# Performance work log

Hardware: AMD Instinct MI355X
Metric: run time of the kernel (lower is better)

The kernel has to match this reference:

```python
"""Two layers of a bidirectional hybrid encoder trunk with parallel gated token mixers.

Each layer (sandwich RMSNorm + adaLN conditioning on every sub-layer):
  1. half-step SwiGLU FFN (macaron, residual weight 1/2)
  2. parallel token mixing: one combined input projection whose columns are
     partitioned into four mixers plus four per-channel branch gates:
       A  multi-head latent attention (low-rank q / kv, decoupled rotary key)
       B  Conformer convolution module (GLU -> depthwise conv 31 -> LayerNorm -> swish -> pointwise)
       C  multi-scale centred mean pooling (windows 2/4/8/16) minus identity, per-group linear, per-channel scale
       D  FNet: real part of the 2-D DFT over (positions, group channels), then a linear map
     each branch is mapped to D_MODEL, merged by sigmoid gates, then one output projection
  3. half-step SwiGLU FFN (macaron, residual weight 1/2)

Inputs: x (BATCH, SEQ, D_MODEL) f32, c (BATCH, D_MODEL) f32, stacked per-layer weights.
Output: (BATCH, SEQ, D_MODEL).
"""
import jax, jax.numpy as jnp
from jax import lax

D_MODEL = 1024
BATCH = 4
SEQ = 8192
DEPTH = 2

D_FF = 2816
FFN_HALF = 0.5
N_HEADS = 8
Q_LORA = 352
KV_LORA = 128
QK_NOPE = 64
QK_ROPE = 32
V_HEAD = 64
ROPE_THETA = 10000.0
Q_BLOCK = 128
CONV_CH = 256
CONV_WIDTH = 31
POOL_WINDOWS = (2, 4, 8, 16)
POOL_GROUPS = 4
POOL_GC = 128
FNET_GROUPS = 4
FNET_GC = 128
N_BRANCH = 4
W_A = Q_LORA + KV_LORA + QK_ROPE
W_B = 2 * CONV_CH
W_C = POOL_GROUPS * POOL_GC
W_D = FNET_GROUPS * FNET_GC
W_MIX = W_A + W_B + W_C + W_D
W_IN = W_MIX + N_BRANCH * D_MODEL
N_SUB = 3
N_MOD = 3 * N_SUB
EPS = 1e-6


def rmsnorm(x, g):
    x32 = x.astype(jnp.float32)
    y = x32 * lax.rsqrt(jnp.mean(x32 * x32, axis=-1, keepdims=True) + EPS)
    return (y * g.astype(jnp.float32)).astype(x.dtype)


def layernorm(x, g, b):
    x32 = x.astype(jnp.float32)
    mu = jnp.mean(x32, axis=-1, keepdims=True)
    xc = x32 - mu
    y = xc * lax.rsqrt(jnp.mean(xc * xc, axis=-1, keepdims=True) + EPS)
    return (y * g.astype(jnp.float32) + b.astype(jnp.float32)).astype(x.dtype)


def modulate(h, shift, scale):
    return h * (1 + scale[:, None, :]) + shift[:, None, :]


def swiglu(h, w_in, w_out):
    gu = h @ w_in
    g, u = jnp.split(gu, 2, axis=-1)
    return (jax.nn.silu(g) * u) @ w_out


def rope_tables(seq, dim):
    pos = jnp.arange(seq, dtype=jnp.float32)
    inv = ROPE_THETA ** (-jnp.arange(0, dim, 2, dtype=jnp.float32) / dim)
    ang = pos[:, None] * inv[None, :]
    return jnp.cos(ang), jnp.sin(ang)


def apply_rope(x, cos, sin):
    x1, x2 = jnp.split(x, 2, axis=-1)
    c = cos.astype(x.dtype)
    s = sin.astype(x.dtype)
    return jnp.concatenate([x1 * c - x2 * s, x1 * s + x2 * c], axis=-1)


def dense_attention(q, k, v):
    B, S, H, Dq = q.shape
    nb = S // Q_BLOCK
    qb = q.reshape(B, nb, Q_BLOCK, H, Dq).transpose(1, 0, 2, 3, 4)
    sm_scale = Dq ** -0.5

    def one_block(qblk):
        s = jnp.einsum('bqhd,bkhd->bhqk', qblk, k).astype(jnp.float32) * sm_scale
        p = jax.nn.softmax(s, axis=-1).astype(v.dtype)
        return jnp.einsum('bhqk,bkhd->bqhd', p, v)

    o = lax.map(one_block, qb)
    return o.transpose(1, 0, 2, 3, 4).reshape(B, S, H, v.shape[-1])


def mla_mixer(za, q_norm_g, w_uq, kv_norm_g, w_ukv, w_a):
    B, S, _ = za.shape
    cq = za[..., :Q_LORA]
    ckv = za[..., Q_LORA:Q_LORA + KV_LORA]
    kr = za[..., Q_LORA + KV_LORA:]
    cos, sin = rope_tables(S, QK_ROPE)
    q = (rmsnorm(cq, q_norm_g) @ w_uq).reshape(B, S, N_HEADS, QK_NOPE + QK_ROPE)
    q_nope, q_rope = q[..., :QK_NOPE], q[..., QK_NOPE:]
    q_rope = apply_rope(q_rope, cos[:, None, :], sin[:, None, :])
    kv = (rmsnorm(ckv, kv_norm_g) @ w_ukv).reshape(B, S, N_HEADS, QK_NOPE + V_HEAD)
    k_nope, v = kv[..., :QK_NOPE], kv[..., QK_NOPE:]
    k_rope = apply_rope(kr, cos, sin)
    k_rope = jnp.broadcast_to(k_rope[:, :, None, :], (B, S, N_HEADS, QK_ROPE))
    qf = jnp.concatenate([q_nope, q_rope], axis=-1)
    kf = jnp.concatenate([k_nope, k_rope], axis=-1)
    o = dense_attention(qf, kf, v).reshape(B, S, N_HEADS * V_HEAD)
    return o @ w_a


def conv_mixer(zb, conv_w, conv_b, ln_g, ln_b, w_b):
    a, gt = jnp.split(zb, 2, axis=-1)
    u = a * jax.nn.sigmoid(gt)
    pad = CONV_WIDTH // 2
    y = lax.conv_general_dilated(
        u, conv_w[:, None, :].astype(u.dtype), window_strides=(1,), padding=[(pad, pad)],
        dimension_numbers=('NWC', 'WIO', 'NWC'), feature_group_count=CONV_CH) + conv_b
    y = jax.nn.silu(layernorm(y, ln_g, ln_b))
    return y @ w_b


def pool_mixer(zc, pool_w, pool_scale, w_c):
    B, S, _ = zc.shape
    ug = zc.reshape(B, S, POOL_GROUPS, POOL_GC)
    cs = jnp.cumsum(ug.astype(jnp.float32), axis=1)
    cs = jnp.pad(cs, ((0, 0), (1, 0), (0, 0), (0, 0)))
    t = jnp.arange(S)
    means = []
    for g, w in enumerate(POOL_WINDOWS):
        lo = w // 2
        hi = w - 1 - lo
        start = jnp.clip(t - lo, 0, S)
        end = jnp.clip(t + hi + 1, 0, S)
        win = cs[:, end, g] - cs[:, start, g]
        cnt = (end - start).astype(jnp.float32)[None, :, None]
        means.append(win / cnt)
    mean = jnp.stack(means, axis=2)
    d = (mean - ug.astype(jnp.float32)).astype(zc.dtype)
    y = jnp.einsum('bsgc,gcd->bsgd', d, pool_w).reshape(B, S, W_C) * pool_scale
    return y @ w_c


def fourier_mixer(zd, w_d):
    B, S, _ = zd.shape
    v = zd.astype(jnp.float32).reshape(B, S, FNET_GROUPS, FNET_GC)
    f = jnp.fft.fft2(v, axes=(1, 3), norm='ortho').real
    return f.astype(zd.dtype).reshape(B, S, W_D) @ w_d


def token_mixer(h, w_in, q_norm_g, w_uq, kv_norm_g, w_ukv, w_a, conv_w, conv_b,
                conv_ln_g, conv_ln_b, w_b, pool_w, pool_scale, w_c, w_d, w_out):
    B, S, D = h.shape
    z = h @ w_in
    za = z[..., :W_A]
    zb = z[..., W_A:W_A + W_B]
    zc = z[..., W_A + W_B:W_A + W_B + W_C]
    zd = z[..., W_A + W_B + W_C:W_MIX]
    gates = jax.nn.sigmoid(z[..., W_MIX:]).reshape(B, S, N_BRANCH, D)
    y_a = mla_mixer(za, q_norm_g, w_uq, kv_norm_g, w_ukv, w_a)
    y_b = conv_mixer(zb, conv_w, conv_b, conv_ln_g, conv_ln_b, w_b)
    y_c = pool_mixer(zc, pool_w, pool_scale, w_c)
    y_d = fourier_mixer(zd, w_d)
    merged = (gates[:, :, 0] * y_a + gates[:, :, 1] * y_b
              + gates[:, :, 2] * y_c + gates[:, :, 3] * y_d)
    return merged @ w_out


def setup_inputs(seed: int = 0) -> dict:
    key = jax.random.key(seed)
    ks = jax.random.split(key, 32)
    f32 = jnp.float32
    L, D = DEPTH, D_MODEL

    def nrm(k, shape, scale):
        return jax.random.normal(k, shape, f32) * scale

    return {
        "x": nrm(ks[0], (BATCH, SEQ, D), 1.0),
        "c": nrm(ks[1], (BATCH, D), 1.0),
        "ada_w": nrm(ks[2], (L, D, N_MOD * D), 0.5 * D ** -0.5),
        "ada_b": nrm(ks[3], (L, N_MOD * D), 0.02),
        "norm_g": 1.0 + nrm(ks[4], (L, 2 * N_SUB, D), 0.02),
        "ffn1_w_in": nrm(ks[5], (L, D, 2 * D_FF), D ** -0.5),
        "ffn1_w_out": nrm(ks[6], (L, D_FF, D), D_FF ** -0.5),
        "ffn2_w_in": nrm(ks[7], (L, D, 2 * D_FF), D ** -0.5),
        "ffn2_w_out": nrm(ks[8], (L, D_FF, D), D_FF ** -0.5),
        "w_in": nrm(ks[9], (L, D, W_IN), D ** -0.5),
        "q_norm_g": 1.0 + nrm(ks[10], (L, Q_LORA), 0.02),
        "w_uq": nrm(ks[11], (L, Q_LORA, N_HEADS * (QK_NOPE + QK_ROPE)), Q_LORA ** -0.5),
        "kv_norm_g": 1.0 + nrm(ks[12], (L, KV_LORA), 0.02),
        "w_ukv": nrm(ks[13], (L, KV_LORA, N_HEADS * (QK_NOPE + V_HEAD)), KV_LORA ** -0.5),
        "w_a": nrm(ks[14], (L, N_HEADS * V_HEAD, D), (N_HEADS * V_HEAD) ** -0.5),
        "conv_w": nrm(ks[15], (L, CONV_WIDTH, CONV_CH), CONV_WIDTH ** -0.5),
        "conv_b": nrm(ks[16], (L, CONV_CH), 0.02),
        "conv_ln_g": 1.0 + nrm(ks[17], (L, CONV_CH), 0.02),
        "conv_ln_b": nrm(ks[18], (L, CONV_CH), 0.02),
        "w_b": nrm(ks[19], (L, CONV_CH, D), CONV_CH ** -0.5),
        "pool_w": nrm(ks[20], (L, POOL_GROUPS, POOL_GC, POOL_GC), POOL_GC ** -0.5),
        "pool_scale": 1.0 + nrm(ks[21], (L, W_C), 0.1),
        "w_c": nrm(ks[22], (L, W_C, D), W_C ** -0.5),
        "w_d": nrm(ks[23], (L, W_D, D), W_D ** -0.5),
        "w_out": nrm(ks[24], (L, D, D), D ** -0.5),
    }


def reference(x, c, ada_w, ada_b, norm_g, ffn1_w_in, ffn1_w_out, ffn2_w_in, ffn2_w_out,
              w_in, q_norm_g, w_uq, kv_norm_g, w_ukv, w_a, conv_w, conv_b, conv_ln_g,
              conv_ln_b, w_b, pool_w, pool_scale, w_c, w_d, w_out):
    B = x.shape[0]
    c_act = jax.nn.silu(c)
    for l in range(DEPTH):
        mod = (c_act @ ada_w[l] + ada_b[l]).reshape(B, N_MOD, D_MODEL)
        h = modulate(rmsnorm(x, norm_g[l, 0]), mod[:, 0], mod[:, 1])
        y = rmsnorm(swiglu(h, ffn1_w_in[l], ffn1_w_out[l]), norm_g[l, 1])
        x = x + FFN_HALF * mod[:, 2][:, None, :] * y
        h = modulate(rmsnorm(x, norm_g[l, 2]), mod[:, 3], mod[:, 4])
        y = token_mixer(h, w_in[l], q_norm_g[l], w_uq[l], kv_norm_g[l], w_ukv[l], w_a[l],
                        conv_w[l], conv_b[l], conv_ln_g[l], conv_ln_b[l], w_b[l],
                        pool_w[l], pool_scale[l], w_c[l], w_d[l], w_out[l])
        x = x + mod[:, 5][:, None, :] * rmsnorm(y, norm_g[l, 3])
        h = modulate(rmsnorm(x, norm_g[l, 4]), mod[:, 6], mod[:, 7])
        y = rmsnorm(swiglu(h, ffn2_w_in[l], ffn2_w_out[l]), norm_g[l, 5])
        x = x + FFN_HALF * mod[:, 8][:, None, :] * y
    return x
```

## Files before the change

### kernel.hip

```cpp
#include <hip/hip_runtime.h>
#include <hip/hip_cooperative_groups.h>
#include <cstdio>
#include <cstdint>
namespace cg = cooperative_groups;
#ifndef DBG_MASK
#define DBG_MASK 0
#endif
namespace pg8 {
#define PG8_LAS __attribute__((address_space(3)))
typedef unsigned short bf16_t;
typedef short bf16x8 __attribute__((ext_vector_type(8)));
typedef float f32x4 __attribute__((ext_vector_type(4)));
typedef unsigned u32x4 __attribute__((ext_vector_type(4)));
constexpr int BM = 256, BK = 64, HALF = 128, HTB = HALF * BK * 2  , STAGE_BYTES = 8 * HTB, NXCD = 8, WGM = 8;

__host__ __device__ __forceinline__ int lds_byte(int r, int c) { const int st = (r >> 4) * 2 + (c >> 5), rr = r & 15, cc = c & 31, ob = rr * 64 + cc * 2; return st * 1024 + (ob ^ (((ob >> 9) & 1) << 5)); }
__host__ __device__ __forceinline__ void stage_rc(int b, int& R, int& C) { const int st = b / 1024, sb = b % 1024, swz = sb ^ (((sb >> 9) & 1) << 5); R = (st >> 1) * 16 + swz / 64; C = (st & 1) * 32 + (swz % 64) / 2; }
__host__ __device__ __forceinline__ int perm32(int rho) { const int n = rho >> 4, i = rho & 15; return 8 * (i >> 2) + 4 * n + (i & 3); }

struct Unit { int pm, pn; };
struct Gemm { const bf16_t* A; const bf16_t* Bt; int M, N, K; };

struct StaticOrder {
    int nM, nN, nwg, G, c;
// ... 324 lines not shown
typedef unsigned v4u __attribute__((ext_vector_type(4)));
typedef unsigned v2u __attribute__((ext_vector_type(2)));
typedef float f32x4 __attribute__((ext_vector_type(4)));
typedef float f32x16 __attribute__((ext_vector_type(16)));
typedef short bf16x8 __attribute__((ext_vector_type(8)));
typedef short s16x4 __attribute__((ext_vector_type(4)));
using pg8::pk2; using pg8::bflo; using pg8::bfhi; using pg8::sigm;

constexpr int NWAVES = 8, NTHR = 512;
constexpr int DM = 1024, BATCH = 4, SEQ = 8192, T = BATCH * SEQ, DEPTH = 2, DFF = 2816;
constexpr int QL = 352, QLP = 384, KVL = 128, WIN = 6144, NMOD = 9;
constexpr float EPS = 1e-6f;
constexpr float C2 = 0.10206207261596577f * 1.4426950408889634f;
constexpr int LDS_BYTES = 131072 + 1024;

constexpr size_t MiB = 1u << 20;
constexpr size_t WS_MOD = 0;
constexpr size_t WS_COS = 512 * 1024, WS_SIN = 1 * MiB;
constexpr size_t WS_TW = 1536 * 1024;
constexpr size_t WS_WDFTC = 1792 * 1024;
constexpr size_t WS_WFFTA = 2 * MiB;
constexpr size_t WS_W64 = 2 * MiB + 256 * 1024;
constexpr size_t WS_W = 4 * MiB;
constexpr size_t W_FFN_IN = 0, W_FFN_OUT = 11 * MiB, W_FFN_STRIDE = 16 * MiB + 512 * 1024;
constexpr size_t W_MIXIN = 33 * MiB;
constexpr size_t W_UQ = 45 * MiB;
constexpr size_t W_UKV = 45 * MiB + 640 * 1024;
constexpr size_t W_A = 46 * MiB, W_B = 47 * MiB, W_C = 47 * MiB + 512 * 1024, W_D = 48 * MiB + 512 * 1024, W_OUT = 49 * MiB + 512 * 1024;
constexpr size_t WS_H = 56 * MiB;
constexpr size_t WS_O = 120 * MiB, WS_YB = 152 * MiB, WS_DP = 168 * MiB, WS_F = 200 * MiB;
constexpr size_t WS_TMP = 232 * MiB;
constexpr size_t WS_ACT = WS_TMP, WS_Y = 408 * MiB;
constexpr size_t WS_ZA = 232 * MiB, WS_U = 264 * MiB, WS_ZC = 280 * MiB, WS_ZD = 312 * MiB, WS_CQN = 344 * MiB, WS_CKVN = 368 * MiB, WS_KR = 376 * MiB;
constexpr size_t WS_Q = 380 * MiB, WS_KN = 428 * MiB, WS_VT = 460 * MiB;
constexpr size_t WS_ZT = 232 * MiB, WS_YP = 296 * MiB, WS_GATES = 232 * MiB;
constexpr size_t WS_END = 512 * MiB;

struct Args { const float* in[25]; float* out; unsigned char* ws; };

struct Ctx { int tid, lane, wave, G, bid; LAS unsigned char* lds; };

DI float wave_sum(float v) {
#pragma unroll
    for (int o = 1; o < 64; o <<= 1) v += __shfl_xor(v, o);
    return v;
}
DI void sincos_turns(double turns, float& sn, float& cs) {
    const double r = turns - __builtin_rint(turns);
    const double x = r * 6.283185307179586476925287, x2 = x * x;
    double ts = x, tc = 1.0, s = x, c = 1.0;
#pragma unroll 1
    for (int k = 1; k <= 14; ++k) { tc = -tc * x2 / (double)((2 * k - 1) * (2 * k)); c += tc; ts = -ts * x2 / (double)((2 * k) * (2 * k + 1)); s += ts; }
    sn = (float)s; cs = (float)c;
}

DI void transpose_item(const float* W, int Kreal, int N, bf16* WT, int Kpad, int mode, LAS float* scr, int item, int lane) {
    const int nblk = N / 32, kb = item / nblk, nb = item % nblk, k0 = 64 * kb, n0 = 32 * nb;
#pragma unroll 8
    for (int i = 0; i < 32; ++i) { const int kk = 2 * i + (lane >> 5); scr[kk * 33 + (lane & 31)] = (k0 + kk < Kreal) ? W[(size_t)(k0 + kk) * N + n0 + (lane & 31)] : 0.f; }
    asm volatile("s_waitcnt lgkmcnt(0)" ::: "memory");
    int r0;
    if (mode == 1) { const int half = N / 2; const int j = n0 >= half ? n0 - half : n0; r0 = (j >> 7) * 256 + (n0 >= half ? 128 : 0) + (j & 127); }
    else if (mode == 2) { if (n0 >= 512 && n0 < 1024) { const int j = (n0 - 512) & 255, gt = (n0 - 512) >> 8; r0 = 512 + (j >> 7) * 256 + gt * 128 + (j & 127); } else r0 = n0; }
    else if (mode == 3) { const int hd = n0 >> 7, c = n0 & 127; r0 = (c >= 64 ? 512 : 0) + hd * 64 + (c & 63); }
    else r0 = n0;
    const int c = lane & 7;
#pragma unroll
    for (int j = 0; j < 4; ++j) { const int n = (lane >> 3) + 8 * j; const LAS float* s = scr + (8 * c) * 33 + n;
        v4u o; o.x = pk2(s[0 * 33], s[1 * 33]); o.y = pk2(s[2 * 33], s[3 * 33]); o.z = pk2(s[4 * 33], s[5 * 33]); o.w = pk2(s[6 * 33], s[7 * 33]);
        *(v4u*)(WT + (size_t)(r0 + n) * Kpad + k0 + 8 * c) = o; }
    asm volatile("s_waitcnt lgkmcnt(0)" ::: "memory");
}

DI void convert_weights(const Ctx& F0, const Args& a, int l) {
    Ctx F = F0; asm volatile("" : "+v"(F.tid), "+v"(F.lane));
    LAS float* scr = (LAS float*)(F.lds + F.wave * 16384);
    bf16* Wb = (bf16*)(a.ws + WS_W);
    const int gw = F.bid * NWAVES + F.wave, NGW = F.G * NWAVES;
    constexpr int I_FI = 16 * 176, I_FO = 44 * 32, I_MI = 16 * 192, I_UQ = 6 * 24, I_UKV = 2 * 32, I_A = 8 * 32, I_B = 4 * 32, I_D = 8 * 32, I_O = 16 * 32;
    constexpr int NITEMS = 2 * I_FI + 2 * I_FO + I_MI + I_UQ + I_UKV + I_A + I_B + I_D + I_O;
    for (int it = gw; it < NITEMS; it += NGW) {
        int r = it;
        if (r < I_FI) { transpose_item(a.in[5] + (size_t)l * DM * 2 * DFF, DM, 2 * DFF, Wb + (W_FFN_IN) / 2, DM, 1, scr, r, F.lane); continue; } r -= I_FI;
        if (r < I_FI) { transpose_item(a.in[7] + (size_t)l * DM * 2 * DFF, DM, 2 * DFF, Wb + (W_FFN_STRIDE + W_FFN_IN) / 2, DM, 1, scr, r, F.lane); continue; } r -= I_FI;
        if (r < I_FO) { transpose_item(a.in[6] + (size_t)l * DFF * DM, DFF, DM, Wb + (W_FFN_OUT) / 2, DFF, 0, scr, r, F.lane); continue; } r -= I_FO;
        if (r < I_FO) { transpose_item(a.in[8] + (size_t)l * DFF * DM, DFF, DM, Wb + (W_FFN_STRIDE + W_FFN_OUT) / 2, DFF, 0, scr, r, F.lane); continue; } r -= I_FO;
        if (r < I_MI) { transpose_item(a.in[9] + (size_t)l * DM * WIN, DM, WIN, Wb + W_MIXIN / 2, DM, 2, scr, r, F.lane); continue; } r -= I_MI;
        if (r < I_UQ) { transpose_item(a.in[11] + (size_t)l * QL * 768, QL, 768, Wb + W_UQ / 2, QLP, 0, scr, r, F.lane); continue; } r -= I_UQ;
        if (r < I_UKV) { transpose_item(a.in[13] + (size_t)l * KVL * 1024, KVL, 1024, Wb + W_UKV / 2, KVL, 3, scr, r, F.lane); continue; } r -= I_UKV;
        if (r < I_A) { transpose_item(a.in[14] + (size_t)l * 512 * DM, 512, DM, Wb + W_A / 2, 512, 0, scr, r, F.lane); continue; } r -= I_A;
        if (r < I_B) { transpose_item(a.in[19] + (size_t)l * 256 * DM, 256, DM, Wb + W_B / 2, 256, 0, scr, r, F.lane); continue; } r -= I_B;
        if (r < I_D) { transpose_item(a.in[23] + (size_t)l * 512 * DM, 512, DM, Wb + W_D / 2, 512, 0, scr, r, F.lane); continue; } r -= I_D;
        transpose_item(a.in[24] + (size_t)l * DM * DM, DM, DM, Wb + W_OUT / 2, DM, 0, scr, r, F.lane);
    }
    const float* pw = a.in[20] + (size_t)l * 4 * 128 * 128; const float* ps = a.in[21] + (size_t)l * 512; const float* wc = a.in[22] + (size_t)l * 512 * DM;
    bf16* WcT = Wb + W_C / 2;
    for (int o = F.bid * NTHR + F.tid; o < 512 * DM; o += F.G * NTHR) {
        const int n = o & 1023, k = o >> 10, g = k >> 7;
        const float* pr = pw + (size_t)k * 128; const float* sc = ps + g * 128; const float* wr = wc + (size_t)(g * 128) * DM + n;
        float acc = 0.f;
#pragma unroll 4
        for (int d = 0; d < 128; ++d) acc += pr[d] * sc[d] * wr[(size_t)d * DM];
        WcT[(size_t)n * 512 + k] = (bf16)(pk2(acc, 0.f) & 0xffffu);
    }
}

DI void build_tables(const Ctx& F, const Args& a) {
    const int gt = F.bid * NTHR + F.tid, NT_ = F.G * NTHR;
    float* cosT = (float*)(a.ws + WS_COS); float* sinT = (float*)(a.ws + WS_SIN);
    for (int o = gt; o < SEQ * 16; o += NT_) { const int s = o >> 4, i = o & 15;
        const float inv = __builtin_amdgcn_exp2f(-(float)i * (13.287712379549449f / 16.0f));
        const float ang = (float)s * inv; float sn, cs; sincos_turns((double)ang * 0.15915494309189533577, sn, cs); cosT[o] = cs; sinT[o] = sn; }
    float* tw = (float*)(a.ws + WS_TW);
    for (int o = gt; o < 8192; o += NT_) { float sn, cs; sincos_turns((double)o / 8192.0, sn, cs); tw[2 * o] = cs; tw[2 * o + 1] = sn; }
    bf16* wdc = (bf16*)(a.ws + WS_WDFTC);
    for (int o = gt; o < 256 * 128; o += NT_) { const int m = o >> 7, c = o & 127, ri = m >> 7, kc = m & 127; float sn, cs; sincos_turns((double)((kc * c) & 127) / 128.0, sn, cs);
        const float v = (ri == 0 ? cs : -sn) * 0.08838834764831845f; wdc[o] = (bf16)(pk2(v, 0.f) & 0xffffu); }
    bf16* wfa = (bf16*)(a.ws + WS_WFFTA);
    for (int o = gt; o < 256 * 256; o += NT_) { const int m = o >> 8, k = o & 255, rp = m >> 7, k1 = m & 127, ri = k >> 7, s1 = k & 127; float sn, cs; sincos_turns((double)((k1 * s1) & 127) / 128.0, sn, cs);
        const float v = (rp == ri ? cs : (rp == 0 ? sn : -sn)) * 0.08838834764831845f; wfa[o] = (bf16)(pk2(v, 0.f) & 0xffffu); }
    bf16* w64 = (bf16*)(a.ws + WS_W64);
    for (int o = gt; o < 256 * 128; o += NT_) { const int m = o >> 7, k = o & 127, ri = k >> 6, s2 = k & 63; float sn, cs; sincos_turns((double)((m * s2) & 63) / 64.0, sn, cs);
        const float v = m < 64 ? (ri == 0 ? cs : sn) * 0.125f : 0.f; w64[o] = (bf16)(pk2(v, 0.f) & 0xffffu); }
}

DI void compute_mod(const Ctx& F, const Args& a) {
    LAS float* sc = (LAS float*)F.lds;
    LAS float* part = (LAS float*)(F.lds + 16384);
    const float* c = a.in[1];
    for (int i = F.tid; i < 4 * DM; i += NTHR) { const float v = c[i]; sc[i] = v * sigm(v); }
    __syncthreads();
    float* mod = (float*)(a.ws + WS_MOD);
    for (int it = F.bid; it < DEPTH * 144; it += F.G) {
        const int l = it / 144, j0 = (it % 144) * 64, j = j0 + F.lane;
        const float* w = a.in[2] + (size_t)l * DM * (NMOD * DM) + j;
        float a0 = 0.f, a1 = 0.f, a2 = 0.f, a3 = 0.f;
        const int kb = F.wave * 128;
#pragma unroll 4
        for (int k = 0; k < 128; ++k) { const float wv = w[(size_t)(kb + k) * (NMOD * DM)]; a0 += sc[kb + k] * wv; a1 += sc[1024 + kb + k] * wv; a2 += sc[2048 + kb + k] * wv; a3 += sc[3072 + kb + k] * wv; }
        part[(F.wave * 4 + 0) * 64 + F.lane] = a0; part[(F.wave * 4 + 1) * 64 + F.lane] = a1; part[(F.wave * 4 + 2) * 64 + F.lane] = a2; part[(F.wave * 4 + 3) * 64 + F.lane] = a3;
        __syncthreads();
        if (F.wave < 4) { float s = a.in[3][(size_t)l * NMOD * DM + j];
#pragma unroll
            for (int w8 = 0; w8 < 8; ++w8) s += part[(w8 * 4 + F.wave) * 64 + F.lane];
            mod[((size_t)l * 4 + F.wave) * (NMOD * DM) + j] = s; }
        __syncthreads();
    }
}

DI void rowwise(const Ctx& F0, const float* xin, const bf16* y, float ymul, const float* gate, const float* gy, float* xout,
                const float* gn, const float* shift, const float* scale, bf16* H, bool has_y, bool has_next) {
    Ctx F = F0; asm volatile("" : "+v"(F.tid), "+v"(F.lane));
    const int gw = F.bid * NWAVES + F.wave, NGW = F.G * NWAVES;
    for (int r = gw; r < T; r += NGW) {
        const int b = r >> 13; const size_t ro = (size_t)r * DM;
        f32x4 x[4];
#pragma unroll
        for (int j = 0; j < 4; ++j) x[j] = *(const f32x4*)(xin + ro + 4 * F.lane + 256 * j);
        if (has_y) {
            f32x4 yv[4]; float ss = 0.f;
#pragma unroll
            for (int j = 0; j < 4; ++j) { const v2u w = *(const v2u*)(y + ro + 4 * F.lane + 256 * j); yv[j] = (f32x4){bflo(w.x), bfhi(w.x), bflo(w.y), bfhi(w.y)};
                ss += (yv[j][0] * yv[j][0] + yv[j][1] * yv[j][1]) + (yv[j][2] * yv[j][2] + yv[j][3] * yv[j][3]); }
            const float ry = __builtin_amdgcn_rsqf(wave_sum(ss) * (1.0f / DM) + EPS) * ymul;
#pragma unroll
            for (int j = 0; j < 4; ++j) { const int c = 4 * F.lane + 256 * j; const f32x4 gt = *(const f32x4*)(gate + (size_t)b * (NMOD * DM) + c), gg = *(const f32x4*)(gy + c);
                x[j] += gt * (yv[j] * ry * gg); }
        }
#pragma unroll
        for (int j = 0; j < 4; ++j) *(f32x4*)(xout + ro + 4 * F.lane + 256 * j) = x[j];
        if (has_next) {
            float ss = 0.f;
#pragma unroll
            for (int j = 0; j < 4; ++j) ss += (x[j][0] * x[j][0] + x[j][1] * x[j][1]) + (x[j][2] * x[j][2] + x[j][3] * x[j][3]);
            const float rx = __builtin_amdgcn_rsqf(wave_sum(ss) * (1.0f / DM) + EPS);
#pragma unroll
            for (int j = 0; j < 4; ++j) { const int c = 4 * F.lane + 256 * j;
                const f32x4 gg = *(const f32x4*)(gn + c), sh = *(const f32x4*)(shift + (size_t)b * (NMOD * DM) + c), sc = *(const f32x4*)(scale + (size_t)b * (NMOD * DM) + c);
                const f32x4 h = (x[j] * rx * gg) * (sc + 1.0f) + sh;
                v2u w; w.x = pk2(h[0], h[1]); w.y = pk2(h[2], h[3]); *(v2u*)(H + ro + c) = w; }
        }
    }
}

DI void mixer_pre(const Ctx& F0, const Args& a, int l) {
    Ctx F = F0; asm volatile("" : "+v"(F.tid), "+v"(F.lane));
    const bf16* ZA = (const bf16*)(a.ws + WS_ZA); const bf16* U = (const bf16*)(a.ws + WS_U); const bf16* ZC = (const bf16*)(a.ws + WS_ZC);
    bf16* cqn = (bf16*)(a.ws + WS_CQN); bf16* ckvn = (bf16*)(a.ws + WS_CKVN); bf16* kr = (bf16*)(a.ws + WS_KR);
    bf16* yb = (bf16*)(a.ws + WS_YB); bf16* dp = (bf16*)(a.ws + WS_DP);
    const float* cosT = (const float*)(a.ws + WS_COS); const float* sinT = (const float*)(a.ws + WS_SIN);
    const float* qg = a.in[10] + (size_t)l * QL; const float* kvg = a.in[12] + (size_t)l * KVL;
    const int gw = F.bid * NWAVES + F.wave, NGW = F.G * NWAVES; const int lane = F.lane;
    for (int r = gw; r < T; r += NGW) {
        const int s = r & 8191;
        const v4u w = *(const v4u*)(ZA + (size_t)r * 512 + lane * 8);
        float f[8] = {bflo(w.x), bfhi(w.x), bflo(w.y), bfhi(w.y), bflo(w.z), bfhi(w.z), bflo(w.w), bfhi(w.w)};
        float ss = 0.f;
#pragma unroll
        for (int j = 0; j < 8; ++j) ss += f[j] * f[j];
        const float ssq = wave_sum(lane < 44 ? ss : 0.f), sskv = wave_sum((lane >= 44 && lane < 60) ? ss : 0.f);
        const float rq = __builtin_amdgcn_rsqf(ssq * (1.0f / QL) + EPS), rkv = __builtin_amdgcn_rsqf(sskv * (1.0f / KVL) + EPS);
        float oth[8];
#pragma unroll
        for (int j = 0; j < 8; ++j) oth[j] = __shfl_xor(f[j], 2);
        if (lane < 44) { const f32x4 g0 = *(const f32x4*)(qg + lane * 8), g1 = *(const f32x4*)(qg + lane * 8 + 4);
            v4u o; o.x = pk2(f[0] * rq * g0[0], f[1] * rq * g0[1]); o.y = pk2(f[2] * rq * g0[2], f[3] * rq * g0[3]); o.z = pk2(f[4] * rq * g1[0], f[5] * rq * g1[1]); o.w = pk2(f[6] * rq * g1[2], f[7] * rq * g1[3]);
            *(v4u*)(cqn + (size_t)r * QLP + lane * 8) = o;
        } else if (lane < 60) { const int c0 = (lane - 44) * 8; const f32x4 g0 = *(const f32x4*)(kvg + c0), g1 = *(const f32x4*)(kvg + c0 + 4);
            v4u o; o.x = pk2(f[0] * rkv * g0[0], f[1] * rkv * g0[1]); o.y = pk2(f[2] * rkv * g0[2], f[3] * rkv * g0[3]); o.z = pk2(f[4] * rkv * g1[0], f[5] * rkv * g1[1]); o.w = pk2(f[6] * rkv * g1[2], f[7] * rkv * g1[3]);
            *(v4u*)(ckvn + (size_t)r * KVL + c0) = o;
            if (lane < 48) { const v4u z = {0u, 0u, 0u, 0u}; *(v4u*)(cqn + (size_t)r * QLP + QL + (lane - 44) * 8) = z; }
        } else { const int hi2 = (lane >= 62), i0 = ((lane - 60) & 1) * 8;
            const f32x4 c0 = *(const f32x4*)(cosT + s * 16 + i0), c1 = *(const f32x4*)(cosT + s * 16 + i0 + 4), s0 = *(const f32x4*)(sinT + s * 16 + i0), s1 = *(const f32x4*)(sinT + s * 16 + i0 + 4);
            float o8[8];
#pragma unroll
            for (int j = 0; j < 8; ++j) { const float cc = j < 4 ? c0[j & 3] : c1[j & 3], sn = j < 4 ? s0[j & 3] : s1[j & 3];
                o8[j] = hi2 ? (oth[j] * sn + f[j] * cc) : (f[j] * cc - oth[j] * sn); }
            v4u o; o.x = pk2(o8[0], o8[1]); o.y = pk2(o8[2], o8[3]); o.z = pk2(o8[4], o8[5]); o.w = pk2(o8[6], o8[7]);
            *(v4u*)(kr + (size_t)r * 32 + hi2 * 16 + i0) = o; }
        { const int g = lane >> 4, wlen = 2 << g, lo = wlen >> 1; float sum[8] = {0.f, 0.f, 0.f, 0.f, 0.f, 0.f, 0.f, 0.f}; int cnt = 0;
          const bf16* zb = ZC + (size_t)(r - s) * 512 + lane * 8;
#pragma unroll 4
          for (int k = 0; k < 16; ++k) { const int sr = s - lo + k;
              if (k < wlen && sr >= 0 && sr < SEQ) { const v4u v = *(const v4u*)(zb + (size_t)sr * 512); ++cnt;
                  sum[0] += bflo(v.x); sum[1] += bfhi(v.x); sum[2] += bflo(v.y); sum[3] += bfhi(v.y); sum[4] += bflo(v.z); sum[5] += bfhi(v.z); sum[6] += bflo(v.w); sum[7] += bfhi(v.w); } }
          const v4u v = *(const v4u*)(zb + (size_t)s * 512); const float ic = 1.0f / (float)cnt;
          v4u o; o.x = pk2(sum[0] * ic - bflo(v.x), sum[1] * ic - bfhi(v.x)); o.y = pk2(sum[2] * ic - bflo(v.y), sum[3] * ic - bfhi(v.y));
          o.z = pk2(sum[4] * ic - bflo(v.z), sum[5] * ic - bfhi(v.z)); o.w = pk2(sum[6] * ic - bflo(v.w), sum[7] * ic - bfhi(v.w));
          *(v4u*)(dp + (size_t)r * 512 + lane * 8) = o; }
    }
    LAS float* lu = (LAS float*)F.lds;
    LAS float* ly = (LAS float*)(F.lds + 62 * 256 * 4);
    const float* cw = a.in[15] + (size_t)l * 31 * 256; const float* cb = a.in[16] + (size_t)l * 256;
    const float* lg = a.in[17] + (size_t)l * 256; const float* lb = a.in[18] + (size_t)l * 256;
    const int ch = F.tid & 255, part = F.tid >> 8;
    float wreg[31];
#pragma unroll
    for (int j = 0; j < 31; ++j) wreg[j] = cw[j * 256 + ch];
    const float bias = cb[ch];
    for (int tile = F.bid; tile < T / 32; tile += F.G) {
        const int t0 = tile * 32, s0 = t0 & 8191, tb = t0 - s0;
        for (int c = F.tid; c < 62 * 32; c += NTHR) { const int row = c >> 5, cc = c & 31, sr = s0 - 15 + row;
            v4u v = {0u, 0u, 0u, 0u}; if (sr >= 0 && sr < SEQ) v = *(const v4u*)(U + (size_t)(tb + sr) * 256 + cc * 8);
            LAS float* d = lu + row * 256 + cc * 8;
            *(LAS f32x4*)d = (f32x4){bflo(v.x), bfhi(v.x), bflo(v.y), bfhi(v.y)}; *(LAS f32x4*)(d + 4) = (f32x4){bflo(v.z), bfhi(v.z), bflo(v.w), bfhi(v.w)}; }
        __syncthreads();
#pragma unroll 2
        for (int tk = 0; tk < 16; ++tk) { const int tok = part * 16 + tk; float acc = bias;
#pragma unroll
            for (int j = 0; j < 31; ++j) acc += wreg[j] * lu[(tok + j) * 256 + ch];
            ly[tok * 256 + ch] = acc; }
        __syncthreads();
#pragma unroll
        for (int q = 0; q < 4; ++q) { const int tok = F.wave * 4 + q; const f32x4 v = *(const LAS f32x4*)(ly + tok * 256 + lane * 4);
            const float mean = wave_sum((v[0] + v[1]) + (v[2] + v[3])) * (1.0f / 256.0f); const f32x4 d = v - mean;
            const float var = wave_sum((d[0] * d[0] + d[1] * d[1]) + (d[2] * d[2] + d[3] * d[3])) * (1.0f / 256.0f);
            const float rs = __builtin_amdgcn_rsqf(var + EPS);
            const f32x4 yn = d * rs * *(const f32x4*)(lg + lane * 4) + *(const f32x4*)(lb + lane * 4);
            v2u o; o.x = pk2(yn[0] * sigm(yn[0]), yn[1] * sigm(yn[1])); o.y = pk2(yn[2] * sigm(yn[2]), yn[3] * sigm(yn[3]));
            *(v2u*)(yb + (size_t)(t0 + tok) * 256 + lane * 4) = o; }
        __syncthreads();
    }
}

constexpr int AK_ROW = 208, AV_ROW = 136, AK_BUF = 64 * AK_ROW, AV_BUF = 64 * AV_ROW;
DI void attn_phase(const Ctx& F0, const bf16* Q, const bf16* Kn, const bf16* Kr, const bf16* Vt, bf16* O) {
    Ctx F = F0; asm volatile("" : "+v"(F.tid), "+v"(F.lane));
    const int tid = F.tid, lane = F.lane, wid = F.wave, r = lane & 31, h = lane >> 5;
    LAS unsigned char* lds = F.lds;
    for (int un = F.bid; un < 1024; un += F.G) {
        const int bh = (un & 7) + 8 * (un >> 8), qb = (un >> 3) & 31, b = bh >> 3, hd = bh & 7;
        const bf16* Qp = Q + ((size_t)bh * SEQ + qb * 256 + wid * 32 + r) * 96 + h * 8;
        bf16x8 qr[6];
#pragma unroll
        for (int d0 = 0; d0 < 6; ++d0) qr[d0] = *(const bf16x8*)(Qp + d0 * 16);
        const bf16* kn_src = Kn + ((size_t)bh * SEQ + (tid >> 3)) * 64 + (tid & 7) * 8;
        const bf16* kr_src = Kr + ((size_t)b * SEQ + ((tid & 255) >> 2)) * 32 + (tid & 3) * 8;
        const bf16* v_src = Vt + ((size_t)bh * 64 + (tid >> 3)) * SEQ + (tid & 7) * 8;
        const int kn_dst = (tid >> 3) * AK_ROW + (tid & 7) * 16, kr_dst = ((tid & 255) >> 2) * AK_ROW + 128 + (tid & 3) * 16, v_dst = 2 * AK_BUF + (tid >> 3) * AV_ROW + (tid & 7) * 16;
        v4u g0, g1, g2;
        g0 = *(const v4u*)kn_src; g1 = *(const v4u*)kr_src; g2 = *(const v4u*)v_src;
        *(LAS v4u*)(lds + kn_dst) = g0; if (tid < 256) *(LAS v4u*)(lds + kr_dst) = g1;
        *(LAS v2u*)(lds + v_dst) = (v2u){g2.x, g2.y}; *(LAS v2u*)(lds + v_dst + 8) = (v2u){g2.z, g2.w};
        __syncthreads();
        f32x16 o0, o1;
#pragma unroll
        for (int i = 0; i < 16; ++i) { o0[i] = 0.f; o1[i] = 0.f; }
        float mrun = -1e30f, lrun = 0.f;
#pragma unroll 1
        for (int t = 0; t < SEQ / 64; ++t) {
            const int cur = t & 1, nxt = cur ^ 1; const bool more = (t + 1 < SEQ / 64);
            if (more) { g0 = *(const v4u*)(kn_src + (size_t)(t + 1) * 64 * 64); g1 = *(const v4u*)(kr_src + (size_t)(t + 1) * 64 * 32); g2 = *(const v4u*)(v_src + (t + 1) * 64); }
            const LAS unsigned char* kb = lds + cur * AK_BUF + r * AK_ROW + h * 16;
            const LAS unsigned char* vb = lds + 2 * AK_BUF + cur * AV_BUF + r * AV_ROW + h * 8;
            f32x16 p0, p1;
#pragma unroll
            for (int i = 0; i < 16; ++i) { p0[i] = 0.f; p1[i] = 0.f; }
#pragma unroll
            for (int d0 = 0; d0 < 6; ++d0) { const bf16x8 a0 = *(const LAS bf16x8*)(kb + d0 * 32), a1 = *(const LAS bf16x8*)(kb + 32 * AK_ROW + d0 * 32);
                p0 = __builtin_amdgcn_mfma_f32_32x32x16_bf16(a0, qr[d0], p0, 0, 0, 0); p1 = __builtin_amdgcn_mfma_f32_32x32x16_bf16(a1, qr[d0], p1, 0, 0, 0); }
            float mx = p0[0];
#pragma unroll
            for (int i = 1; i < 16; ++i) mx = fmaxf(mx, p0[i]);
#pragma unroll
            for (int i = 0; i < 16; ++i) mx = fmaxf(mx, p1[i]);
            mx = fmaxf(mx, __shfl_xor(mx, 32));
            const float mnew = fmaxf(mrun, mx), alpha = __builtin_amdgcn_exp2f(mrun - mnew); mrun = mnew;
            float ps = 0.f;
#pragma unroll
            for (int i = 0; i < 16; ++i) { p0[i] = __builtin_amdgcn_exp2f(p0[i] - mnew); p1[i] = __builtin_amdgcn_exp2f(p1[i] - mnew); ps += p0[i] + p1[i]; }
            lrun = lrun * alpha + ps;
#pragma unroll
            for (int i = 0; i < 16; ++i) { o0[i] *= alpha; o1[i] *= alpha; }
#pragma unroll
            for (int st = 0; st < 4; ++st) {
                v4u pw;
                if (st == 0) { pw.x = pk2(p0[0], p0[1]); pw.y = pk2(p0[2], p0[3]); pw.z = pk2(p0[4], p0[5]); pw.w = pk2(p0[6], p0[7]); }
                else if (st == 1) { pw.x = pk2(p0[8], p0[9]); pw.y = pk2(p0[10], p0[11]); pw.z = pk2(p0[12], p0[13]); pw.w = pk2(p0[14], p0[15]); }
                else if (st == 2) { pw.x = pk2(p1[0], p1[1]); pw.y = pk2(p1[2], p1[3]); pw.z = pk2(p1[4], p1[5]); pw.w = pk2(p1[6], p1[7]); }
                else { pw.x = pk2(p1[8], p1[9]); pw.y = pk2(p1[10], p1[11]); pw.z = pk2(p1[12], p1[13]); pw.w = pk2(p1[14], p1[15]); }
                const bf16x8 pb = __builtin_bit_cast(bf16x8, pw);
                const v2u va0 = *(const LAS v2u*)(vb + st * 32), va1 = *(const LAS v2u*)(vb + st * 32 + 16);
                const v2u vc0 = *(const LAS v2u*)(vb + 32 * AV_ROW + st * 32), vc1 = *(const LAS v2u*)(vb + 32 * AV_ROW + st * 32 + 16);
                const bf16x8 fa = __builtin_bit_cast(bf16x8, (v4u){va0.x, va0.y, va1.x, va1.y}), fc = __builtin_bit_cast(bf16x8, (v4u){vc0.x, vc0.y, vc1.x, vc1.y});
                o0 = __builtin_amdgcn_mfma_f32_32x32x16_bf16(fa, pb, o0, 0, 0, 0); o1 = __builtin_amdgcn_mfma_f32_32x32x16_bf16(fc, pb, o1, 0, 0, 0);
            }
            if (more) { *(LAS v4u*)(lds + nxt * AK_BUF + kn_dst) = g0; if (tid < 256) *(LAS v4u*)(lds + nxt * AK_BUF + kr_dst) = g1;
                *(LAS v2u*)(lds + nxt * AV_BUF + v_dst) = (v2u){g2.x, g2.y}; *(LAS v2u*)(lds + nxt * AV_BUF + v_dst + 8) = (v2u){g2.z, g2.w}; }
            __syncthreads();
        }
        const float ltot = lrun + __shfl_xor(lrun, 32), inv = 1.0f / ltot;
        bf16* Op = O + ((size_t)b * SEQ + qb * 256 + wid * 32 + r) * 512 + hd * 64 + 4 * h;
#pragma unroll
        for (int g = 0; g < 4; ++g) {
            v2u w0, w1; w0.x = pk2(o0[4 * g] * inv, o0[4 * g + 1] * inv); w0.y = pk2(o0[4 * g + 2] * inv, o0[4 * g + 3] * inv);
            w1.x = pk2(o1[4 * g] * inv, o1[4 * g + 1] * inv); w1.y = pk2(o1[4 * g + 2] * inv, o1[4 * g + 3] * inv);
            *(v2u*)(Op + 8 * g) = w0; *(v2u*)(Op + 32 + 8 * g) = w1; }
    }
}

template <class Epi> DI void run_gemm(const Ctx& F, const bf16* A, const bf16* Bt, int M, int N, int K, const Epi& E) {
    int Kv = K; asm volatile("" : "+s"(Kv)); pg8::Gemm g{A, Bt, M, N, Kv}; pg8::StaticOrder S; S.init(M, N, F.G, F.bid);
    pg8::gemm_phase<Epi, pg8::StaticOrder, true, true>((PG8_LAS unsigned char*)F.lds, g, S, E);
}

#if defined(__HIP_DEVICE_COMPILE__)
typedef const __attribute__((address_space(4))) Args* ArgsP;
DI Args load_args(ArgsP p) { asm volatile("" : "+s"(p)); Args r; const __attribute__((address_space(4))) unsigned long long* q = (const __attribute__((address_space(4))) unsigned long long*)p; unsigned long long* d = (unsigned long long*)&r;
#pragma unroll
    for (int i = 0; i < (int)(sizeof(Args) / 8); ++i) d[i] = q[i];
    return r; }
#define KERNARG_PTR() ((ArgsP)__builtin_amdgcn_kernarg_segment_ptr())
#else
typedef const Args* ArgsP;
__host__ __device__ static inline Args load_args(ArgsP p) { return *p; }
#define KERNARG_PTR() ((ArgsP)nullptr)
#endif
#define LOADARGS() const Args a = load_args(ap0); unsigned char* const ws = a.ws; bf16* const Wb = (bf16*)(ws + WS_W); bf16* const H = (bf16*)(ws + WS_H); bf16* const ACT = (bf16*)(ws + WS_ACT); bf16* const Y = (bf16*)(ws + WS_Y); float* const X = a.out; \
    const float* const mod = (const float*)(ws + WS_MOD); const float* const ng = a.in[4] + (size_t)l * 6 * DM; const float* const modl = mod + (size_t)l * 4 * NMOD * DM; (void)Wb; (void)H; (void)ACT; (void)Y; (void)X; (void)ng; (void)modl;

#define GSYNC() do { asm volatile("s_waitcnt vmcnt(0) lgkmcnt(0)" ::: "memory"); grid.sync(); __builtin_amdgcn_fence(__ATOMIC_ACQUIRE, "agent"); asm volatile("s_waitcnt vmcnt(0)" ::: "memory"); } while (0)
__global__ void __launch_bounds__(NTHR, 2) fwd_megakernel(Args a_unused) {
    extern __shared__ __attribute__((aligned(16))) unsigned char lds_raw[];
    cg::grid_group grid = cg::this_grid();
    Ctx F; F.tid = threadIdx.x; F.lane = F.tid & 63; F.wave = __builtin_amdgcn_readfirstlane(F.tid >> 6); F.G = gridDim.x; F.bid = blockIdx.x; F.lds = (LAS unsigned char*)lds_raw;
    const ArgsP ap0 = KERNARG_PTR();

    { const int l = 0; LOADARGS();
      build_tables(F, a);
      compute_mod(F, a);
      convert_weights(F, a, 0); }
    GSYNC();
    { const int l = 0; LOADARGS();
      rowwise(F, a.in[0], nullptr, 0.f, nullptr, nullptr, X, a.in[4], mod + 0 * DM, mod + 1 * DM, H, false, true); }
    GSYNC();

#pragma unroll 1
    for (int l = 0; l < DEPTH; ++l) {
#pragma unroll 1
        for (int half = 0; half < 2; ++half) {
            { LOADARGS(); pg8::EpiSwiglu E{ACT, DFF}; run_gemm(F, H, Wb + (half * W_FFN_STRIDE + W_FFN_IN) / 2, T, 2 * DFF, DM, E); }
            GSYNC();
            { LOADARGS(); pg8::EpiPlain E{Y, DM}; run_gemm(F, ACT, Wb + (half * W_FFN_STRIDE + W_FFN_OUT) / 2, T, DM, DFF, E); }
            GSYNC();
            { LOADARGS();
              if (half == 0) rowwise(F, X, Y, 0.5f, modl + 2 * DM, ng + 1 * DM, X, ng + 2 * DM, modl + 3 * DM, modl + 4 * DM, H, true, true);
              else {
                const bool nxt = (l + 1 < DEPTH);
                rowwise(F, X, Y, 0.5f, modl + 8 * DM, ng + 5 * DM, X, ng + 6 * DM, modl + 4 * NMOD * DM, modl + 4 * NMOD * DM + DM, H, true, nxt);
                if (nxt) convert_weights(F, a, l + 1);
              } }
            GSYNC();
            if (half == 0) {
                { LOADARGS(); pg8::EpiMixA E{(bf16*)(ws + WS_ZA), (bf16*)(ws + WS_U), (bf16*)(ws + WS_ZC), (bf16*)(ws + WS_ZD)}; run_gemm(F, H, Wb + W_MIXIN / 2, T, 2048, DM, E); }
                GSYNC();
                { LOADARGS(); mixer_pre(F, a, l); }
                GSYNC();
                { LOADARGS(); pg8::EpiDftC E{(bf16*)(ws + WS_ZT)}; run_gemm(F, (const bf16*)(ws + WS_WDFTC), (const bf16*)(ws + WS_ZD), 256, T * 4, 128, E); }
                { LOADARGS(); pg8::EpiQ E{(bf16*)(ws + WS_Q), (const float*)(ws + WS_COS), (const float*)(ws + WS_SIN), C2}; run_gemm(F, (const bf16*)(ws + WS_CQN), Wb + W_UQ / 2, T, 768, QLP, E); }
                { LOADARGS(); pg8::EpiK E{(bf16*)(ws + WS_KN)}; run_gemm(F, (const bf16*)(ws + WS_CKVN), Wb + W_UKV / 2, T, 512, KVL, E); }
                { LOADARGS(); pg8::EpiVt E{(bf16*)(ws + WS_VT)}; run_gemm(F, Wb + W_UKV / 2 + 512 * KVL, (const bf16*)(ws + WS_CKVN), 512, T, KVL, E); }
                GSYNC();
                { LOADARGS(); pg8::EpiFftA E{(bf16*)(ws + WS_YP), (const pg8::f32x2_t*)(ws + WS_TW)}; run_gemm(F, (const bf16*)(ws + WS_WFFTA), (const bf16*)(ws + WS_ZT), 256, T * 4, 256, E); }
                { LOADARGS(); attn_phase(F, (const bf16*)(ws + WS_Q), (const bf16*)(ws + WS_KN), (const bf16*)(ws + WS_KR), (const bf16*)(ws + WS_VT), (bf16*)(ws + WS_O)); }
                GSYNC();
                { LOADARGS(); pg8::EpiFftC E{(bf16*)(ws + WS_F)}; run_gemm(F, (const bf16*)(ws + WS_W64), (const bf16*)(ws + WS_YP), 256, T * 8, 128, E); }
                GSYNC();
                { LOADARGS(); pg8::EpiSigm E{(bf16*)(ws + WS_GATES), 4096}; run_gemm(F, H, Wb + W_MIXIN / 2 + (size_t)2048 * DM, T, 4096, DM, E); }
                GSYNC();
#pragma unroll 1
                for (int br = 0; br < 4; ++br) { LOADARGS();
                    const bf16* A = br == 0 ? (const bf16*)(ws + WS_O) : br == 1 ? (const bf16*)(ws + WS_YB) : br == 2 ? (const bf16*)(ws + WS_DP) : (const bf16*)(ws + WS_F);
                    const bf16* B = br == 0 ? Wb + W_A / 2 : br == 1 ? Wb + W_B / 2 : br == 2 ? Wb + W_C / 2 : Wb + W_D / 2;
                    pg8::EpiMerge E{H, (const bf16*)(ws + WS_GATES), br}; run_gemm(F, A, B, T, DM, br == 1 ? 256 : 512, E);
                }
                GSYNC();
                { LOADARGS(); pg8::EpiPlain E{Y, DM}; run_gemm(F, H, Wb + W_OUT / 2, T, DM, DM, E); }
                GSYNC();
                { LOADARGS(); rowwise(F, X, Y, 1.0f, modl + 5 * DM, ng + 3 * DM, X, ng + 4 * DM, modl + 6 * DM, modl + 7 * DM, H, true, true); }
                GSYNC();
            }
        }
    }
}

extern "C" void kernel_launch(void* const* d_in, const int* in_sizes, int n_in, void* d_out, int out_size, void* d_ws, size_t ws_size, hipStream_t stream) {
    static int grid = 0;
    if (grid == 0) {
        int dev = 0, cus = 0, per_cu = 0;
        hipGetDevice(&dev); hipDeviceGetAttribute(&cus, hipDeviceAttributeMultiprocessorCount, dev);
        hipFuncSetAttribute((const void*)fwd_megakernel, hipFuncAttributeMaxDynamicSharedMemorySize, LDS_BYTES);
        hipOccupancyMaxActiveBlocksPerMultiprocessor(&per_cu, (const void*)fwd_megakernel, NTHR, LDS_BYTES);
        (void)hipGetLastError();
        if (n_in != 25 || ws_size < WS_END || per_cu < 1) { fprintf(stderr, "kernel_launch: unexpected config n_in %d ws %zu per_cu %d\n", n_in, ws_size, per_cu); if (per_cu < 1) per_cu = 1; }
        grid = cus > 0 ? cus : 256;
    }
    Args a{};
    for (int i = 0; i < 25; ++i) a.in[i] = (const float*)d_in[i];
    a.out = (float*)d_out; a.ws = (unsigned char*)d_ws;
    void* args[] = {&a};
    hipError_t e = hipLaunchCooperativeKernel((const void*)fwd_megakernel, dim3(grid), dim3(NTHR), args, LDS_BYTES, stream);
    if (e != hipSuccess) fprintf(stderr, "cooperative launch failed: %s (grid %d)\n", hipGetErrorString(e), grid);
}
```

Baseline: 8.313 ms.

## Use lazy softmax rescaling in attention and unroll rowwise norm by two rows

The attention inner loop now folds the negative running max into the MFMA accumulator's initial value. It rescales the output and normaliser only when a new score exceeds the current reference by more than a threshold, which drops the per-tile subtraction and the alpha rescale in the common case. The rowwise residual/RMSNorm routine now processes two rows per wave iteration, issuing all loads for both rows before computing, so more memory traffic is in flight. The lazy rescale lets exponentials reach values up to 2^8 before renormalising, which slightly changes the numerics and adds a wave-wide vote.

Result: faster. 8.003 ms (-3.7%).

```diff
diff --git a/kernel.hip b/kernel.hip
--- a/kernel.hip
+++ b/kernel.hip
@@ -500,34 +500,39 @@
                 const float* gn, const float* shift, const float* scale, bf16* H, bool has_y, bool has_next) {
     Ctx F = F0; asm volatile("" : "+v"(F.tid), "+v"(F.lane));
     const int gw = F.bid * NWAVES + F.wave, NGW = F.G * NWAVES;
-    for (int r = gw; r < T; r += NGW) {
-        const int b = r >> 13; const size_t ro = (size_t)r * DM;
-        f32x4 x[4];
-#pragma unroll
-        for (int j = 0; j < 4; ++j) x[j] = *(const f32x4*)(xin + ro + 4 * F.lane + 256 * j);
-        if (has_y) {
-            f32x4 yv[4]; float ss = 0.f;
-#pragma unroll
-            for (int j = 0; j < 4; ++j) { const v2u w = *(const v2u*)(y + ro + 4 * F.lane + 256 * j); yv[j] = (f32x4){bflo(w.x), bfhi(w.x), bflo(w.y), bfhi(w.y)};
-                ss += (yv[j][0] * yv[j][0] + yv[j][1] * yv[j][1]) + (yv[j][2] * yv[j][2] + yv[j][3] * yv[j][3]); }
-            const float ry = __builtin_amdgcn_rsqf(wave_sum(ss) * (1.0f / DM) + EPS) * ymul;
-#pragma unroll
-            for (int j = 0; j < 4; ++j) { const int c = 4 * F.lane + 256 * j; const f32x4 gt = *(const f32x4*)(gate + (size_t)b * (NMOD * DM) + c), gg = *(const f32x4*)(gy + c);
-                x[j] += gt * (yv[j] * ry * gg); }
-        }
-#pragma unroll
-        for (int j = 0; j < 4; ++j) *(f32x4*)(xout + ro + 4 * F.lane + 256 * j) = x[j];
-        if (has_next) {
-            float ss = 0.f;
-#pragma unroll
-            for (int j = 0; j < 4; ++j) ss += (x[j][0] * x[j][0] + x[j][1] * x[j][1]) + (x[j][2] * x[j][2] + x[j][3] * x[j][3]);
-            const float rx = __builtin_amdgcn_rsqf(wave_sum(ss) * (1.0f / DM) + EPS);
-#pragma unroll
-            for (int j = 0; j < 4; ++j) { const int c = 4 * F.lane + 256 * j;
-                const f32x4 gg = *(const f32x4*)(gn + c), sh = *(const f32x4*)(shift + (size_t)b * (NMOD * DM) + c), sc = *(const f32x4*)(scale + (size_t)b * (NMOD * DM) + c);
-                const f32x4 h = (x[j] * rx * gg) * (sc + 1.0f) + sh;
-                v2u w; w.x = pk2(h[0], h[1]); w.y = pk2(h[2], h[3]); *(v2u*)(H + ro + c) = w; }
-        }
+    for (int rb = gw; rb < T; rb += 2 * NGW) {
+        f32x4 x[2][4]; f32x4 yv[2][4];
+#pragma unroll
+        for (int u = 0; u < 2; ++u) { const int r = rb + u * NGW; if (r < T) { const size_t ro = (size_t)r * DM;
+#pragma unroll
+            for (int j = 0; j < 4; ++j) x[u][j] = *(const f32x4*)(xin + ro + 4 * F.lane + 256 * j);
+            if (has_y) {
+#pragma unroll
+                for (int j = 0; j < 4; ++j) { const v2u w = *(const v2u*)(y + ro + 4 * F.lane + 256 * j); yv[u][j] = (f32x4){bflo(w.x), bfhi(w.x), bflo(w.y), bfhi(w.y)}; } } } }
+#pragma unroll
+        for (int u = 0; u < 2; ++u) { const int r = rb + u * NGW; if (r < T) { const int b = r >> 13; const size_t ro = (size_t)r * DM;
+            if (has_y) {
+                float ss = 0.f;
+#pragma unroll
+                for (int j = 0; j < 4; ++j) ss += (yv[u][j][0] * yv[u][j][0] + yv[u][j][1] * yv[u][j][1]) + (yv[u][j][2] * yv[u][j][2] + yv[u][j][3] * yv[u][j][3]);
+                const float ry = __builtin_amdgcn_rsqf(wave_sum(ss) * (1.0f / DM) + EPS) * ymul;
+#pragma unroll
+                for (int j = 0; j < 4; ++j) { const int c = 4 * F.lane + 256 * j; const f32x4 gt = *(const f32x4*)(gate + (size_t)b * (NMOD * DM) + c), gg = *(const f32x4*)(gy + c);
+                    x[u][j] += gt * (yv[u][j] * ry * gg); }
+            }
+#pragma unroll
+            for (int j = 0; j < 4; ++j) *(f32x4*)(xout + ro + 4 * F.lane + 256 * j) = x[u][j];
+            if (has_next) {
+                float ss = 0.f;
+#pragma unroll
+                for (int j = 0; j < 4; ++j) ss += (x[u][j][0] * x[u][j][0] + x[u][j][1] * x[u][j][1]) + (x[u][j][2] * x[u][j][2] + x[u][j][3] * x[u][j][3]);
+                const float rx = __builtin_amdgcn_rsqf(wave_sum(ss) * (1.0f / DM) + EPS);
+#pragma unroll
+                for (int j = 0; j < 4; ++j) { const int c = 4 * F.lane + 256 * j;
+                    const f32x4 gg = *(const f32x4*)(gn + c), sh = *(const f32x4*)(shift + (size_t)b * (NMOD * DM) + c), sc = *(const f32x4*)(scale + (size_t)b * (NMOD * DM) + c);
+                    const f32x4 h = (x[u][j] * rx * gg) * (sc + 1.0f) + sh;
+                    v2u w; w.x = pk2(h[0], h[1]); w.y = pk2(h[2], h[3]); *(v2u*)(H + ro + c) = w; }
+            } } }
     }
 }
 
@@ -631,35 +636,37 @@
         *(LAS v4u*)(lds + kn_dst) = g0; if (tid < 256) *(LAS v4u*)(lds + kr_dst) = g1;
         *(LAS v2u*)(lds + v_dst) = (v2u){g2.x, g2.y}; *(LAS v2u*)(lds + v_dst + 8) = (v2u){g2.z, g2.w};
         __syncthreads();
-        f32x16 o0, o1;
-#pragma unroll
-        for (int i = 0; i < 16; ++i) { o0[i] = 0.f; o1[i] = 0.f; }
-        float mrun = -1e30f, lrun = 0.f;
+        f32x16 o0, o1, negm;
+#pragma unroll
+        for (int i = 0; i < 16; ++i) { o0[i] = 0.f; o1[i] = 0.f; negm[i] = 0.f; }
+        float lrun = 0.f;
 #pragma unroll 1
         for (int t = 0; t < SEQ / 64; ++t) {
             const int cur = t & 1, nxt = cur ^ 1; const bool more = (t + 1 < SEQ / 64);
             if (more) { g0 = *(const v4u*)(kn_src + (size_t)(t + 1) * 64 * 64); g1 = *(const v4u*)(kr_src + (size_t)(t + 1) * 64 * 32); g2 = *(const v4u*)(v_src + (t + 1) * 64); }
             const LAS unsigned char* kb = lds + cur * AK_BUF + r * AK_ROW + h * 16;
             const LAS unsigned char* vb = lds + 2 * AK_BUF + cur * AV_BUF + r * AV_ROW + h * 8;
-            f32x16 p0, p1;
-#pragma unroll
-            for (int i = 0; i < 16; ++i) { p0[i] = 0.f; p1[i] = 0.f; }
+            f32x16 p0 = negm, p1 = negm;
 #pragma unroll
             for (int d0 = 0; d0 < 6; ++d0) { const bf16x8 a0 = *(const LAS bf16x8*)(kb + d0 * 32), a1 = *(const LAS bf16x8*)(kb + 32 * AK_ROW + d0 * 32);
                 p0 = __builtin_amdgcn_mfma_f32_32x32x16_bf16(a0, qr[d0], p0, 0, 0, 0); p1 = __builtin_amdgcn_mfma_f32_32x32x16_bf16(a1, qr[d0], p1, 0, 0, 0); }
-            float mx = p0[0];
-#pragma unroll
-            for (int i = 1; i < 16; ++i) mx = fmaxf(mx, p0[i]);
-#pragma unroll
-            for (int i = 0; i < 16; ++i) mx = fmaxf(mx, p1[i]);
-            mx = fmaxf(mx, __shfl_xor(mx, 32));
-            const float mnew = fmaxf(mrun, mx), alpha = __builtin_amdgcn_exp2f(mrun - mnew); mrun = mnew;
-            float ps = 0.f;
-#pragma unroll
-            for (int i = 0; i < 16; ++i) { p0[i] = __builtin_amdgcn_exp2f(p0[i] - mnew); p1[i] = __builtin_amdgcn_exp2f(p1[i] - mnew); ps += p0[i] + p1[i]; }
-            lrun = lrun * alpha + ps;
-#pragma unroll
-            for (int i = 0; i < 16; ++i) { o0[i] *= alpha; o1[i] *= alpha; }
+            float mx = __builtin_fmaxf(__builtin_fmaxf(p0[0], p0[1]), p1[0]);
+#pragma unroll
+            for (int i = 2; i < 16; i += 2) mx = __builtin_fmaxf(__builtin_fmaxf(mx, p0[i]), p0[i + 1]);
+#pragma unroll
+            for (int i = 1; i < 15; i += 2) mx = __builtin_fmaxf(__builtin_fmaxf(mx, p1[i]), p1[i + 1]);
+            mx = __builtin_fmaxf(mx, p1[15]);
+            mx = __builtin_fmaxf(mx, __shfl_xor(mx, 32));
+            if (t == 0 || __any(mx > 8.0f)) {
+                const float dl = (t == 0) ? mx : __builtin_fmaxf(mx, 0.f), f = (t == 0) ? 1.0f : __builtin_amdgcn_exp2f(-dl);
+#pragma unroll
+                for (int i = 0; i < 16; ++i) { p0[i] -= dl; p1[i] -= dl; negm[i] -= dl; o0[i] *= f; o1[i] *= f; }
+                lrun *= f;
+            }
+            float ps0 = 0.f, ps1 = 0.f;
+#pragma unroll
+            for (int i = 0; i < 16; ++i) { p0[i] = __builtin_amdgcn_exp2f(p0[i]); p1[i] = __builtin_amdgcn_exp2f(p1[i]); ps0 += p0[i]; ps1 += p1[i]; }
+            lrun += ps0 + ps1;
 #pragma unroll
             for (int st = 0; st < 4; ++st) {
                 v4u pw;
```
